# Optimization experiments

Measured on AMD Instinct MI355X. Metric: run time of the kernel, lower is better.

Reference implementation:

```python
"""Hybrid bidirectional encoder block: parallel S5 state-space and FNet Fourier mixers with Griffin-style sigmoid-gated merge, SwiGLU FFN, adaLN conditioning.

Inputs:
  x (BATCH, SEQ, D_MODEL) float32 residual stream
  c (BATCH, D_MODEL) float32 per-sequence conditioning vector
  plus per-layer parameters stacked on a leading DEPTH axis.
Output: (BATCH, SEQ, D_MODEL).
"""
import math
import jax, jax.numpy as jnp
from jax import lax

D_MODEL = 2048
BATCH = 4
SEQ = 8192
DEPTH = 1

S5_WIDTH = D_MODEL // 4
S5_GROUP = 16
S5_GROUPS = S5_WIDTH // S5_GROUP
S5_STATE = 64
N_DIR = 2
DT_MIN = 1e-3
DT_MAX = 1e-1
FNET_WIDTH = D_MODEL - S5_WIDTH
FNET_GROUP = 256
FNET_GROUPS = FNET_WIDTH // FNET_GROUP
IN_WIDTH = S5_WIDTH + FNET_WIDTH + 2 * D_MODEL
D_FF = -(-8 * D_MODEL // (3 * 256)) * 256
N_MOD = 6
EPS = 1e-6


def rms_norm(x, g):
    xf = x.astype(jnp.float32)
    y = xf * lax.rsqrt(jnp.mean(xf * xf, axis=-1, keepdims=True) + EPS)
    return (y * g.astype(jnp.float32)).astype(x.dtype)


def modulate(h, shift, scale):
    return h * (1.0 + scale[:, None, :]) + shift[:, None, :]


def _complex_combine(left, right):
    a1r, a1i, b1r, b1i = left
    a2r, a2i, b2r, b2i = right
    ar = a2r * a1r - a2i * a1i
    ai = a2r * a1i + a2i * a1r
    br = a2r * b1r - a2i * b1i + b2r
    bi = a2r * b1i + a2i * b1r + b2i
    return ar, ai, br, bi


def s5_direction(u, lam_re, lam_im, log_step, b_re, b_im, c_re, c_im, reverse):
    """One S5 scan direction.
    u: (B, S, G, Hg) float32; lam_*: (G, N); log_step: (G,); b_*: (G, N, Hg); c_*: (G, Hg, N).
    Returns Re(C state): (B, S, G, Hg)."""
    dt = jnp.exp(log_step)[:, None]
    mag = jnp.exp(lam_re * dt)
    ang = lam_im * dt
    lb_re = mag * jnp.cos(ang)
    lb_im = mag * jnp.sin(ang)
    den = lam_re * lam_re + lam_im * lam_im
    num_re = lb_re - 1.0
    num_im = lb_im
    coef_re = (num_re * lam_re + num_im * lam_im) / den
    coef_im = (num_im * lam_re - num_re * lam_im) / den
    bb_re = coef_re[..., None] * b_re - coef_im[..., None] * b_im
    bb_im = coef_re[..., None] * b_im + coef_im[..., None] * b_re
    bu_re = jnp.einsum('bsgh,gnh->bsgn', u, bb_re)
    bu_im = jnp.einsum('bsgh,gnh->bsgn', u, bb_im)
    a_re = jnp.broadcast_to(lb_re, bu_re.shape)
    a_im = jnp.broadcast_to(lb_im, bu_im.shape)
    _, _, st_re, st_im = lax.associative_scan(
        _complex_combine, (a_re, a_im, bu_re, bu_im), axis=1, reverse=reverse)
    return (jnp.einsum('bsgn,ghn->bsgh', st_re, c_re)
            - jnp.einsum('bsgn,ghn->bsgh', st_im, c_im))


def s5_branch(u_in, lam_re, lam_im, log_step, b_re, b_im, c_re, c_im, d_skip, w_glu):
    """u_in: (B, S, S5_WIDTH). Bidirectional S5 + D skip + GELU/GLU. Returns (B, S, S5_WIDTH)."""
    bsz, seq, _ = u_in.shape
    u = u_in.astype(jnp.float32).reshape(bsz, seq, S5_GROUPS, S5_GROUP)
    f32 = lambda t: t.astype(jnp.float32)
    y = d_skip.astype(jnp.float32).reshape(S5_GROUPS, S5_GROUP) * u
    for d in range(N_DIR):
        y = y + s5_direction(u, f32(lam_re[d]), f32(lam_im[d]), f32(log_step[d]),
                             f32(b_re[d]), f32(b_im[d]), f32(c_re[d]), f32(c_im[d]),
                             reverse=(d == 1))
    y = jax.nn.gelu(y.reshape(bsz, seq, S5_WIDTH)).astype(u_in.dtype)
    val, gate = jnp.split(y @ w_glu, 2, axis=-1)
    return val * jax.nn.sigmoid(gate)


def fnet_branch(u_in):
    """u_in: (B, S, FNET_WIDTH). Real part of orthonormal 2-D DFT over (positions, group channels)."""
    bsz, seq, _ = u_in.shape
    u = u_in.astype(jnp.float32).reshape(bsz, seq, FNET_GROUPS, FNET_GROUP)
    z = jnp.fft.fft2(u, axes=(1, 3), norm='ortho').real
    return z.reshape(bsz, seq, FNET_WIDTH).astype(u_in.dtype)


def setup_inputs(seed: int = 0) -> dict:
    key = jax.random.key(seed)
    ks = jax.random.split(key, 24)
    nrm = jax.random.normal

    def dense(k, shape, fan_in):
        return nrm(k, shape, jnp.float32) * (fan_in ** -0.5)

    L = DEPTH
    x = nrm(ks[0], (BATCH, SEQ, D_MODEL), jnp.float32)
    c = nrm(ks[1], (BATCH, D_MODEL), jnp.float32)
    w_ada = dense(ks[2], (L, D_MODEL, N_MOD * D_MODEL), D_MODEL)
    b_ada = 0.01 * nrm(ks[3], (L, N_MOD * D_MODEL), jnp.float32)
    norm_mix = 1.0 + 0.01 * nrm(ks[4], (L, D_MODEL), jnp.float32)
    w_in = dense(ks[5], (L, D_MODEL, IN_WIDTH), D_MODEL)
    sshape = (L, N_DIR, S5_GROUPS, S5_STATE)
    s5_lambda_re = -0.5 + 0.01 * nrm(ks[6], sshape, jnp.float32)
    s5_lambda_im = (jnp.pi * jnp.arange(S5_STATE, dtype=jnp.float32)
                    + 0.01 * nrm(ks[7], sshape, jnp.float32))
    s5_log_step = jax.random.uniform(ks[8], (L, N_DIR, S5_GROUPS), jnp.float32,
                                     math.log(DT_MIN), math.log(DT_MAX))
    bshape = (L, N_DIR, S5_GROUPS, S5_STATE, S5_GROUP)
    s5_b_re = dense(ks[9], bshape, 2 * S5_GROUP)
    s5_b_im = dense(ks[10], bshape, 2 * S5_GROUP)
    cshape = (L, N_DIR, S5_GROUPS, S5_GROUP, S5_STATE)
    s5_c_re = dense(ks[11], cshape, 2 * S5_STATE)
    s5_c_im = dense(ks[12], cshape, 2 * S5_STATE)
    s5_d = nrm(ks[13], (L, S5_WIDTH), jnp.float32)
    w_s5_glu = dense(ks[14], (L, S5_WIDTH, 2 * S5_WIDTH), S5_WIDTH)
    w_branch_s5 = dense(ks[15], (L, S5_WIDTH, D_MODEL), S5_WIDTH)
    w_branch_fnet = dense(ks[16], (L, FNET_WIDTH, D_MODEL), FNET_WIDTH)
    w_out = dense(ks[17], (L, D_MODEL, D_MODEL), D_MODEL)
    norm_ffn = 1.0 + 0.01 * nrm(ks[18], (L, D_MODEL), jnp.float32)
    w_ffn_in = dense(ks[19], (L, D_MODEL, 2 * D_FF), D_MODEL)
    w_ffn_out = dense(ks[20], (L, D_FF, D_MODEL), D_FF)
    norm_final = 1.0 + 0.01 * nrm(ks[21], (D_MODEL,), jnp.float32)
    return {"x": x, "c": c, "w_ada": w_ada, "b_ada": b_ada, "norm_mix": norm_mix,
            "w_in": w_in, "s5_lambda_re": s5_lambda_re, "s5_lambda_im": s5_lambda_im,
            "s5_log_step": s5_log_step, "s5_b_re": s5_b_re, "s5_b_im": s5_b_im,
            "s5_c_re": s5_c_re, "s5_c_im": s5_c_im, "s5_d": s5_d, "w_s5_glu": w_s5_glu,
            "w_branch_s5": w_branch_s5, "w_branch_fnet": w_branch_fnet, "w_out": w_out,
            "norm_ffn": norm_ffn, "w_ffn_in": w_ffn_in, "w_ffn_out": w_ffn_out,
            "norm_final": norm_final}


def reference(x, c, w_ada, b_ada, norm_mix, w_in, s5_lambda_re, s5_lambda_im, s5_log_step,
              s5_b_re, s5_b_im, s5_c_re, s5_c_im, s5_d, w_s5_glu, w_branch_s5, w_branch_fnet,
              w_out, norm_ffn, w_ffn_in, w_ffn_out, norm_final):
    c_act = jax.nn.silu(c)
    for l in range(DEPTH):
        mod = c_act @ w_ada[l] + b_ada[l]
        sh_m, sc_m, g_m, sh_f, sc_f, g_f = jnp.split(mod, N_MOD, axis=-1)

        h = modulate(rms_norm(x, norm_mix[l]), sh_m, sc_m)
        proj = h @ w_in[l]
        o1 = S5_WIDTH
        o2 = o1 + FNET_WIDTH
        o3 = o2 + D_MODEL
        y_s5 = s5_branch(proj[..., :o1], s5_lambda_re[l], s5_lambda_im[l], s5_log_step[l],
                         s5_b_re[l], s5_b_im[l], s5_c_re[l], s5_c_im[l], s5_d[l], w_s5_glu[l])
        y_fn = fnet_branch(proj[..., o1:o2])
        gate_s5 = jax.nn.sigmoid(proj[..., o2:o3])
        gate_fn = jax.nn.sigmoid(proj[..., o3:])
        merged = gate_s5 * (y_s5 @ w_branch_s5[l]) + gate_fn * (y_fn @ w_branch_fnet[l])
        x = x + g_m[:, None, :] * (merged @ w_out[l])

        h2 = modulate(rms_norm(x, norm_ffn[l]), sh_f, sc_f)
        a, b = jnp.split(h2 @ w_ffn_in[l], 2, axis=-1)
        x = x + g_f[:, None, :] * ((jax.nn.silu(a) * b) @ w_ffn_out[l])
    return rms_norm(x, norm_final)
```

## Files before the change

kernel.hip:

```cpp
#include <hip/hip_runtime.h>
#include <hip/hip_cooperative_groups.h>
#include <cstdio>
namespace cg = cooperative_groups;

#ifndef ONE_LAUNCH
#define ONE_LAUNCH 1
#endif

#define LAS __attribute__((address_space(3)))
typedef unsigned short bf16_t;
typedef short bf16x8 __attribute__((ext_vector_type(8)));
typedef float f32x4 __attribute__((ext_vector_type(4)));
typedef float f32x2 __attribute__((ext_vector_type(2)));
typedef unsigned u32x4 __attribute__((ext_vector_type(4)));
typedef unsigned u32x2 __attribute__((ext_vector_type(2)));

constexpr int NTHR = 512;
constexpr int MTOK = 32768, DM = 2048, SEQ = 8192, NB = 4;
constexpr int DFF = 5632;
constexpr int LDS_STAGE = 131072;
constexpr int LDS_BYTES = LDS_STAGE + 16;
constexpr int NPH = 14;

constexpr size_t al256(size_t x) { return (x + 255) & ~(size_t)255; }
// ... 18 lines not shown
constexpr size_t WS_KTAB  = WS_CDM + 512ull * 512 * 2;
constexpr size_t WS_TOEP  = WS_KTAB + 2ull * 32 * 64 * 256 * 4;
constexpr size_t WS_BST   = WS_TOEP + 32ull * 512 * 768 * 2;
constexpr size_t WS_H     = WS_BST + 32ull * 256 * 512 * 2;
constexpr size_t WS_A5    = WS_H + 32768ull * 2048 * 2;
constexpr size_t WS_SST   = WS_A5 + 32ull * 1024 * 768 * 2;
constexpr size_t WS_V     = WS_SST + 32ull * 1024 * 256 * 4;
constexpr size_t WS_Y5    = WS_H;
constexpr size_t WS_YS5   = WS_V + 16384ull * 3072 * 2 + 32768ull * 4096 * 2 + 16384ull * 2048 * 2;
constexpr size_t WS_GATES = WS_V + 16384ull * 3072 * 2;
constexpr size_t WS_UT    = WS_GATES + 32768ull * 4096 * 2;
constexpr size_t WS_YFN   = WS_UT;
constexpr size_t WS_ACT   = WS_GATES;
constexpr size_t WS_CSW   = WS_UT + 1536ull * 32768 * 2;
constexpr size_t WS_PBUF  = WS_UT;
constexpr size_t WS_END   = WS_CSW + 2ull * 2048 * 1536 * 2;
static_assert(WS_END <= (1ull << 30), "workspace map must fit 1 GiB");
static_assert(WS_YS5 == WS_UT + 16384ull * 2048 * 2 && WS_YS5 + 32768ull * 512 * 2 <= WS_CSW, "YS5 sits behind PBUF inside the UT region");
static_assert(32768ull * 5632 * 2 == 32768ull * 4096 * 2 + 1536ull * 32768 * 2, "ACT alias");

typedef __bf16 bf16x2_t __attribute__((ext_vector_type(2)));
__device__ __forceinline__ unsigned pk2(float lo, float hi) { const f32x2 v = {lo, hi}; const bf16x2_t r = __builtin_convertvector(v, bf16x2_t); return __builtin_bit_cast(unsigned, r); }
__device__ __forceinline__ float bflo(unsigned w) { return __uint_as_float(w << 16); }
__device__ __forceinline__ float bfhi(unsigned w) { return __uint_as_float(w & 0xffff0000u); }
__device__ __forceinline__ float bf1(bf16_t w) { return __uint_as_float(((unsigned)w) << 16); }
__device__ __forceinline__ float fsigmoid(float x) { return __builtin_amdgcn_rcpf(1.0f + __builtin_amdgcn_exp2f(-1.44269504f * x)); }
__device__ __forceinline__ float gelu_tanh(float y) { const float z = 1.5957691216f * (y + 0.044715f * y * y * y); return y * fsigmoid(z); }
__device__ __forceinline__ float wave_sum(float v) {
#pragma unroll
    for (int o = 1; o < 64; o <<= 1) v += __shfl_xor(v, o);
    return v;
}
__device__ __forceinline__ u32x4 pack8(const f32x4 a, const f32x4 b) { u32x4 w; w.x = pk2(a[0], a[1]); w.y = pk2(a[2], a[3]); w.z = pk2(b[0], b[1]); w.w = pk2(b[2], b[3]); return w; }
__device__ __forceinline__ void st16_wt(void* p, u32x4 v) { asm volatile("global_store_dwordx4 %0, %1, off sc1\n\ts_nop 1" :: "v"(p), "v"(v) : "memory"); }
__device__ __forceinline__ void st16_wt_nt(void* p, u32x4 v) { asm volatile("global_store_dwordx4 %0, %1, off sc1 nt\n\ts_nop 1" :: "v"(p), "v"(v) : "memory"); }

#define XB_TMO      128
#define XB_XCNT(j)  (256  + 64 * (j))
#define XB_XSUB(j)  (1280 + 64 * (j))
#define XB_XGEN(j)  (2304 + 64 * (j))
#define XB_TOP      3328
#define XB_TOPGEN   3392
#define XCD_BAR_WORDS 3456
#define XB_SPIN_CAP (1u << 18)
__device__ __forceinline__ unsigned xb_ld(unsigned* p)              { return __hip_atomic_load(p, __ATOMIC_RELAXED, __HIP_MEMORY_SCOPE_AGENT); }
__device__ __forceinline__ unsigned xb_add(unsigned* p, unsigned v) { return __hip_atomic_fetch_add(p, v, __ATOMIC_RELAXED, __HIP_MEMORY_SCOPE_AGENT); }
__device__ __forceinline__ unsigned xb_xcc_id() { return (unsigned)__builtin_amdgcn_s_getreg((3 << 11) | 20) & 0xFu; }
#define XB_SPIN(cond, bar) do { unsigned _sp = 0; while (cond) { __builtin_amdgcn_s_sleep(1); \
    if ((++_sp & 255u) == 0u) { if (xb_ld(&(bar)[XB_TMO])) break; if (_sp > XB_SPIN_CAP) { atomicAdd(&(bar)[XB_TMO], 1u); break; } } } } while (0)
struct XcdBarrier { unsigned* bar; unsigned x; volatile LAS unsigned* st; };
__device__ __forceinline__ XcdBarrier xcd_barrier_post(unsigned* bar, volatile LAS unsigned* st) {
    XcdBarrier b; b.bar = bar; b.x = xb_xcc_id(); b.st = st;
    if (threadIdx.x == 0) (void)xb_add(&bar[XB_XCNT(b.x)], 1u);
    return b;
}
__device__ __forceinline__ void xcd_barrier_complete(unsigned* bar, unsigned x, unsigned& nloc, unsigned& nx) {
    const unsigned G = gridDim.x * gridDim.y * gridDim.z;
    unsigned sum, cnt, mine, sp = 0u;
    for (;;) {
        sum = 0u; cnt = 0u; mine = 0u;
#pragma unroll
        for (unsigned j = 0; j < 16; ++j) { const unsigned c = xb_ld(&bar[XB_XCNT(j)]); sum += c; cnt += (c > 0u) ? 1u : 0u; mine = (j == x) ? c : mine; }
        if (sum == G) break;
        __builtin_amdgcn_s_sleep(1);
        if ((++sp & 255u) == 0u) { if (xb_ld(&bar[XB_TMO])) break; if (sp > XB_SPIN_CAP) { atomicAdd(&bar[XB_TMO], 1u); break; } }
    }
    nloc = mine > 0u ? mine : 1u; nx = cnt > 0u ? cnt : 1u;
}
// ... 126 lines not shown
        if (wr == 1) PG8_BAR;
    }
    PG8_WAIT_V(0);
    PG8_BAR;
#undef PG8_SA
#undef PG8_SB
#undef PG8_STAGE
#undef PG8_LDA
#undef PG8_LDB
#undef PG8_MMA
#undef PG8_WAIT_V
#undef PG8_WAIT_L
#undef PG8_BAR
#undef PG8_SCHED
}
}
using pg8::Unit;
typedef f32x4 Acc[2][2][4][2];

#define EPI_ROWLOOP for (int ai = 0; ai < 2; ++ai) _Pragma("unroll") for (int m = 0; m < 4; ++m)
#define EPI_ROW (u.pm * 256 + ai * 128 + wr * 64 + m * 16 + fr)

struct EpiInProj {
    static constexpr bool PERM = true;
    bf16_t* A5; bf16_t* GATES;
    __device__ __forceinline__ void operator()(const Acc& acc, const Unit& u, int wr, int wc, int fr, int fq) const {
        const int cw = wc * 32 + 8 * fq;
        if (u.pn < 2) {
#pragma unroll
            EPI_ROWLOOP { const int row = EPI_ROW;
#pragma unroll
                for (int bj = 0; bj < 2; ++bj) { const int col = u.pn * 256 + bj * 128 + cw; const int gq = col >> 4, h0 = col & 15;
                    bf16_t* dst = A5 + ((size_t)gq * 1024 + (row >> 5)) * 768 + (row & 31) * 16 + h0;
                    st16_wt(dst, pack8(acc[ai][bj][m][0], acc[ai][bj][m][1])); } }
        } else {
#pragma unroll
            EPI_ROWLOOP { const int row = EPI_ROW; bf16_t* rowp = GATES + (size_t)row * 4096 + (u.pn - 2) * 256 + cw;
#pragma unroll
                for (int bj = 0; bj < 2; ++bj) { f32x4 v0 = acc[ai][bj][m][0], v1 = acc[ai][bj][m][1];
#pragma unroll
                    for (int j = 0; j < 4; ++j) { v0[j] = fsigmoid(v0[j]); v1[j] = fsigmoid(v1[j]); }
                    st16_wt_nt(rowp + bj * 128, pack8(v0, v1)); } }
        }
    }
};
struct EpiBf16 {
    static constexpr bool PERM = true;
    bf16_t* O; int ldc;
    __device__ __forceinline__ void operator()(const Acc& acc, const Unit& u, int wr, int wc, int fr, int fq) const {
        const int cw = u.pn * 256 + wc * 32 + 8 * fq;
#pragma unroll
        EPI_ROWLOOP { bf16_t* rowp = O + (size_t)EPI_ROW * ldc + cw;
#pragma unroll
            for (int bj = 0; bj < 2; ++bj) st16_wt(rowp + bj * 128, pack8(acc[ai][bj][m][0], acc[ai][bj][m][1])); }
    }
};
struct EpiF32 {
    static constexpr bool PERM = false;
    float* C;
    __device__ __forceinline__ void operator()(const Acc& acc, const Unit& u, int wr, int wc, int fr, int fq) const {
        const int cw = u.pn * 256 + wc * 32 + 4 * fq;
#pragma unroll
        EPI_ROWLOOP { float* rowp = C + ((size_t)u.z * 1024 + EPI_ROW) * 256 + cw;
#pragma unroll
            for (int bj = 0; bj < 2; ++bj)
#pragma unroll
                for (int n = 0; n < 2; ++n) *(f32x4*)(rowp + bj * 128 + n * 16) = acc[ai][bj][m][n]; }
    }
};
struct EpiDFT {
    static constexpr bool PERM = true;
    bf16_t* V; const float* UNQ;
    __device__ __forceinline__ void operator()(const Acc& acc, const Unit& u, int wr, int wc, int fr, int fq) const {
        const float sc = 0.011048543456039806f;
        const int cw = wc * 32 + 8 * fq; const int b = u.z >> 2, part = u.z & 3;
        f32x4 nq[2][2];
#pragma unroll
        for (int bj = 0; bj < 2; ++bj) { const float* np = UNQ + (size_t)(part * 4 + b) * 1536 + u.pn * 256 + bj * 128 + cw; const float sg = (fr & 1) ? -1.f : 1.f;
            nq[bj][0] = *(const f32x4*)np * sg; nq[bj][1] = *(const f32x4*)(np + 4) * sg; }
#pragma unroll
        EPI_ROWLOOP { const int k = 2 * EPI_ROW + (part & 1);
            bf16_t* rowp = V + ((size_t)b * 4096 + k) * 3072 + (part >> 1) * 1536 + u.pn * 256 + cw;
#pragma unroll
            for (int bj = 0; bj < 2; ++bj) st16_wt(rowp + bj * 128, pack8((acc[ai][bj][m][0] + nq[bj][0]) * sc, (acc[ai][bj][m][1] + nq[bj][1]) * sc)); }
    }
};
struct EpiBf16Z {
    static constexpr bool PERM = true;
    bf16_t* O; int ldc;
    __device__ __forceinline__ void operator()(const Acc& acc, const Unit& u, int wr, int wc, int fr, int fq) const {
        const int cw = u.z * 256 + wc * 32 + 8 * fq;
#pragma unroll
        EPI_ROWLOOP { bf16_t* rowp = O + (size_t)EPI_ROW * ldc + cw;
#pragma unroll
            for (int bj = 0; bj < 2; ++bj) st16_wt(rowp + bj * 128, pack8(acc[ai][bj][m][0], acc[ai][bj][m][1])); }
    }
};
struct EpiMergePQ {
    static constexpr bool PERM = true;
    const bf16_t* PB; const bf16_t* G; bf16_t* MG;
    __device__ __forceinline__ void operator()(const Acc& acc, const Unit& u, int wr, int wc, int fr, int fq) const {
        const int cw = u.pn * 256 + wc * 32 + 8 * fq;
#pragma unroll
        for (int ai = 0; ai < 2; ++ai)
#pragma unroll
        for (int mh = 0; mh < 2; ++mh) {
            u32x4 pw[2][2], g1[2][2], g2[2][2];
#pragma unroll
            for (int mm = 0; mm < 2; ++mm) { const int m = 2 * mh + mm; const int r = EPI_ROW; const int b = r >> 12, k = r & 4095;
                const size_t t1 = (size_t)b * 8192 + k, t2 = (size_t)b * 8192 + ((8192 - k) & 8191);
#pragma unroll
                for (int bj = 0; bj < 2; ++bj) { const int col = cw + bj * 128;
                    pw[mm][bj] = *(const u32x4*)(PB + (size_t)r * 2048 + col); g1[mm][bj] = *(const u32x4*)(G + t1 * 4096 + col); g2[mm][bj] = *(const u32x4*)(G + t2 * 4096 + col); } }
            asm volatile("" ::: "memory");
#pragma unroll
            for (int mm = 0; mm < 2; ++mm) { const int m = 2 * mh + mm; const int r = EPI_ROW; const int b = r >> 12, k = r & 4095;
                const size_t t1 = (size_t)b * 8192 + k, t2 = (size_t)b * 8192 + ((8192 - k) & 8191);
#pragma unroll
                for (int bj = 0; bj < 2; ++bj) { const int col = cw + bj * 128; const u32x4 pq = pw[mm][bj], ga = g1[mm][bj], gb = g2[mm][bj];
                    const f32x4 p0 = {bflo(pq.x), bfhi(pq.x), bflo(pq.y), bfhi(pq.y)}, p1 = {bflo(pq.z), bfhi(pq.z), bflo(pq.w), bfhi(pq.w)};
                    const f32x4 a0 = {bflo(ga.x), bfhi(ga.x), bflo(ga.y), bfhi(ga.y)}, a1 = {bflo(ga.z), bfhi(ga.z), bflo(ga.w), bfhi(ga.w)};
                    const f32x4 c0 = {bflo(gb.x), bfhi(gb.x), bflo(gb.y), bfhi(gb.y)}, c1 = {bflo(gb.z), bfhi(gb.z), bflo(gb.w), bfhi(gb.w)};
                    const f32x4 q0 = acc[ai][bj][m][0], q1 = acc[ai][bj][m][1];
                    st16_wt(MG + t1 * 2048 + col, pack8(a0 * (p0 + q0) * 0.0625f, a1 * (p1 + q1) * 0.0625f));
                    if (k != 0) st16_wt(MG + t2 * 2048 + col, pack8(c0 * (p0 - q0) * 0.0625f, c1 * (p1 - q1) * 0.0625f)); } }
            asm volatile("" ::: "memory");
        }
    }
};
struct EpiS5Out {
    static constexpr bool PERM = true;
    bf16_t* Y5;
    __device__ __forceinline__ void operator()(const Acc& acc, const Unit& u, int wr, int wc, int fr, int fq) const {
        const int cw = u.pn * 256 + wc * 32 + 8 * fq;
#pragma unroll
        EPI_ROWLOOP { const int r = EPI_ROW; const int b = r >> 8, c = r & 255;
#pragma unroll
            for (int bj = 0; bj < 2; ++bj) { const int col = cw + bj * 128; const int t = col >> 4, h0 = col & 15;
                f32x4 v0 = acc[ai][bj][m][0], v1 = acc[ai][bj][m][1];
#pragma unroll
                for (int j = 0; j < 4; ++j) { v0[j] = gelu_tanh(v0[j]); v1[j] = gelu_tanh(v1[j]); }
                st16_wt(Y5 + (size_t)(b * 8192 + c * 32 + t) * 512 + u.z * 16 + h0, pack8(v0, v1)); } }
    }
};
template <int MODE> struct EpiGated {
    static constexpr bool PERM = true;
    bf16_t* O; int ldc;
    __device__ __forceinline__ void operator()(const Acc& acc, const Unit& u, int wr, int wc, int fr, int fq) const {
        const int cw = u.pn * 128 + wc * 32 + 8 * fq;
#pragma unroll
        EPI_ROWLOOP { bf16_t* rowp = O + (size_t)EPI_ROW * ldc + cw;
            f32x4 v0, v1;
#pragma unroll
            for (int j = 0; j < 4; ++j) {
                const float p0 = acc[ai][0][m][0][j], q0 = acc[ai][1][m][0][j], p1 = acc[ai][0][m][1][j], q1 = acc[ai][1][m][1][j];
                if (MODE == 0) { v0[j] = p0 * fsigmoid(q0); v1[j] = p1 * fsigmoid(q1); }
                else { v0[j] = p0 * fsigmoid(p0) * q0; v1[j] = p1 * fsigmoid(p1) * q1; } }
            st16_wt(rowp, pack8(v0, v1)); }
    }
};
template <bool ADD> struct EpiMerge {
    static constexpr bool PERM = true;
    const bf16_t* G; bf16_t* MG;
    __device__ __forceinline__ void operator()(const Acc& acc, const Unit& u, int wr, int wc, int fr, int fq) const {
        const int cw = u.pn * 256 + wc * 32 + 8 * fq;
#pragma unroll
        for (int ai = 0; ai < 2; ++ai) {
            u32x4 gw[4][2], ow[4][2];
#pragma unroll
            for (int m = 0; m < 4; ++m)
#pragma unroll
                for (int bj = 0; bj < 2; ++bj) { const int row = EPI_ROW; const int col = cw + bj * 128;
                    gw[m][bj] = *(const u32x4*)(G + (size_t)row * 4096 + col);
                    if (ADD) ow[m][bj] = *(const u32x4*)(MG + (size_t)row * 2048 + col); }
            asm volatile("" ::: "memory");
#pragma unroll
            for (int m = 0; m < 4; ++m)
#pragma unroll
                for (int bj = 0; bj < 2; ++bj) { const int row = EPI_ROW; const int col = cw + bj * 128; const u32x4 g4 = gw[m][bj];
                    f32x4 v0 = acc[ai][bj][m][0], v1 = acc[ai][bj][m][1];
                    v0[0] *= bflo(g4.x); v0[1] *= bfhi(g4.x); v0[2] *= bflo(g4.y); v0[3] *= bfhi(g4.y);
                    v1[0] *= bflo(g4.z); v1[1] *= bfhi(g4.z); v1[2] *= bflo(g4.w); v1[3] *= bfhi(g4.w);
                    if (ADD) { const u32x4 o4 = ow[m][bj];
                        v0[0] += bflo(o4.x); v0[1] += bfhi(o4.x); v0[2] += bflo(o4.y); v0[3] += bfhi(o4.y);
                        v1[0] += bflo(o4.z); v1[1] += bfhi(o4.z); v1[2] += bflo(o4.w); v1[3] += bfhi(o4.w); }
                    st16_wt(MG + (size_t)row * 2048 + col, pack8(v0, v1)); }
            asm volatile("" ::: "memory");
        }
    }
};
struct EpiResidB {
    static constexpr bool PERM = true;
    const bf16_t* X1B; bf16_t* X2B; const float* gate;
    __device__ __forceinline__ void operator()(const Acc& acc, const Unit& u, int wr, int wc, int fr, int fq) const {
        const int cw = u.pn * 256 + wc * 32 + 8 * fq; const int b = u.pm >> 5;
        f32x4 gv[2][2];
#pragma unroll
        for (int bj = 0; bj < 2; ++bj)
#pragma unroll
            for (int n = 0; n < 2; ++n) gv[bj][n] = *(const f32x4*)(gate + (size_t)b * 12288 + cw + bj * 128 + 4 * n);
#pragma unroll
        for (int ai = 0; ai < 2; ++ai) {
            u32x4 xw[4][2];
#pragma unroll
            for (int m = 0; m < 4; ++m)
#pragma unroll
                for (int bj = 0; bj < 2; ++bj) xw[m][bj] = *(const u32x4*)(X1B + (size_t)EPI_ROW * 2048 + cw + bj * 128);
            asm volatile("" ::: "memory");
#pragma unroll
            for (int m = 0; m < 4; ++m)
#pragma unroll
                for (int bj = 0; bj < 2; ++bj) { const u32x4 w = xw[m][bj];
                    f32x4 v0 = gv[bj][0] * acc[ai][bj][m][0], v1 = gv[bj][1] * acc[ai][bj][m][1];
                    v0[0] += bflo(w.x); v0[1] += bfhi(w.x); v0[2] += bflo(w.y); v0[3] += bfhi(w.y);
                    v1[0] += bflo(w.z); v1[1] += bfhi(w.z); v1[2] += bflo(w.w); v1[3] += bfhi(w.w);
                    st16_wt(X2B + (size_t)EPI_ROW * 2048 + cw + bj * 128, pack8(v0, v1)); }
            asm volatile("" ::: "memory");
        }
    }
};
struct EpiResidX {
    static constexpr bool PERM = true;
    const float* base; bf16_t* X1B; const float* gate; const float* gw; bf16_t* XS; float* SSQ;
    __device__ __forceinline__ void operator()(const Acc& acc, const Unit& u, int wr, int wc, int fr, int fq) const {
        const int cw = u.pn * 256 + wc * 32 + 8 * fq; const int b = u.pm >> 5;
        f32x4 gv[2][2], gx[2][2];
#pragma unroll
        for (int bj = 0; bj < 2; ++bj)
#pragma unroll
            for (int n = 0; n < 2; ++n) { gv[bj][n] = *(const f32x4*)(gate + (size_t)b * 12288 + cw + bj * 128 + 4 * n); gx[bj][n] = *(const f32x4*)(gw + (size_t)b * 2048 + cw + bj * 128 + 4 * n); }
#pragma unroll
        EPI_ROWLOOP { const int row = EPI_ROW; const size_t off = (size_t)row * 2048 + cw; float t = 0.f;
            f32x4 bs[2][2];
#pragma unroll
            for (int bj = 0; bj < 2; ++bj)
#pragma unroll
                for (int n = 0; n < 2; ++n) bs[bj][n] = *(const f32x4*)(base + off + bj * 128 + 4 * n);
            asm volatile("" ::: "memory");
#pragma unroll
            for (int bj = 0; bj < 2; ++bj) { const f32x4 x0 = bs[bj][0] + gv[bj][0] * acc[ai][bj][m][0], x1 = bs[bj][1] + gv[bj][1] * acc[ai][bj][m][1];
                t += (x0[0] * x0[0] + x0[1] * x0[1]) + (x0[2] * x0[2] + x0[3] * x0[3]) + (x1[0] * x1[0] + x1[1] * x1[1]) + (x1[2] * x1[2] + x1[3] * x1[3]);
                st16_wt(X1B + off + bj * 128, pack8(x0, x1));
                st16_wt(XS + off + bj * 128, pack8(x0 * gx[bj][0], x1 * gx[bj][1])); }
            t += __shfl_xor(t, 16); t += __shfl_xor(t, 32);
            if (fq == 0) SSQ[(size_t)row * 32 + u.pn * 4 + wc] = t;
            asm volatile("" ::: "memory"); }
    }
};
struct EpiSwiGLU {
    static constexpr bool PERM = true;
    bf16_t* O; const float* RSTD; const float* BIAS;
    __device__ __forceinline__ void operator()(const Acc& acc, const Unit& u, int wr, int wc, int fr, int fq) const {
        const int cw = u.pn * 128 + wc * 32 + 8 * fq; const int b = u.pm >> 5;
        f32x4 bia[2][2];
#pragma unroll
        for (int bj = 0; bj < 2; ++bj)
#pragma unroll
            for (int n = 0; n < 2; ++n) bia[bj][n] = *(const f32x4*)(BIAS + (size_t)b * 11264 + u.pn * 256 + bj * 128 + wc * 32 + 8 * fq + 4 * n);
        float rsv[2][4];
#pragma unroll
        EPI_ROWLOOP rsv[ai][m] = RSTD[EPI_ROW];
        asm volatile("" ::: "memory");
#pragma unroll
        EPI_ROWLOOP { const int row = EPI_ROW; const float rs = rsv[ai][m]; bf16_t* rowp = O + (size_t)row * DFF + cw;
            f32x4 v0, v1;
#pragma unroll
            for (int j = 0; j < 4; ++j) {
                const float p0 = rs * acc[ai][0][m][0][j] + bia[0][0][j], q0 = rs * acc[ai][1][m][0][j] + bia[1][0][j];
                const float p1 = rs * acc[ai][0][m][1][j] + bia[0][1][j], q1 = rs * acc[ai][1][m][1][j] + bia[1][1][j];
                v0[j] = p0 * fsigmoid(p0) * q0; v1[j] = p1 * fsigmoid(p1) * q1; }
            st16_wt_nt(rowp, pack8(v0, v1)); }
    }
};

struct Ctx {
    LAS unsigned char* lds; int tid, lane, wave, G, bid;
    const float *x, *c, *w_ada, *b_ada, *norm_mix, *w_in, *lam_re, *lam_im, *log_step, *b_re, *b_im, *c_re, *c_im, *s5_d, *w_glu, *w_bs5, *w_bfn, *w_out, *norm_ffn, *w_ffi, *w_ffo, *norm_final;
    float* out; unsigned char* ws;
};

__device__ __forceinline__ void p0_adaln(const Ctx& F) {
    LAS float* cact = (LAS float*)F.lds;
    LAS float* red = (LAS float*)(F.lds + 32768);
    float* mod = (float*)(F.ws + WS_MOD);
    for (int i = F.tid; i < 8192; i += NTHR) { const float v = F.c[i]; cact[i] = v / (1.0f + __expf(-v)); }
    __syncthreads();
    for (int chunk = F.bid; chunk < 256; chunk += F.G) {
        const int j0 = chunk * 48, q = F.tid % 12, rl = F.tid / 12;
        f32x4 a0 = {0.f, 0.f, 0.f, 0.f}, a1 = a0, a2 = a0, a3 = a0;
        if (rl < 42) {
#pragma unroll 7
            for (int k = rl; k < 2048; k += 42) { const f32x4 w = *(const f32x4*)(F.w_ada + (size_t)k * 12288 + j0 + 4 * q);
                a0 += cact[k] * w; a1 += cact[2048 + k] * w; a2 += cact[4096 + k] * w; a3 += cact[6144 + k] * w; }
            *(LAS f32x4*)(red + (rl * 4 + 0) * 48 + 4 * q) = a0; *(LAS f32x4*)(red + (rl * 4 + 1) * 48 + 4 * q) = a1;
            *(LAS f32x4*)(red + (rl * 4 + 2) * 48 + 4 * q) = a2; *(LAS f32x4*)(red + (rl * 4 + 3) * 48 + 4 * q) = a3;
        }
        __syncthreads();
        if (F.tid < 192) { const int b = F.tid / 48, j = F.tid % 48; float s = 0.f;
            for (int r = 0; r < 42; ++r) s += red[(r * 4 + b) * 48 + j];
            mod[b * 12288 + j0 + j] = s + F.b_ada[j0 + j]; }
        __syncthreads();
    }
}

// ... 208 lines not shown
        const int ch = row >> 2, b = row & 3;
        bf16_t* rp = UT + (size_t)ch * 32768 + b * 8192;
        float alt = 0.f;
#pragma unroll
        for (int i = 0; i < 16; ++i) { const u32x4 w = *(const u32x4*)(rp + (size_t)(F.lane + 64 * i) * 8);
            *(LAS u32x4*)(img + (F.lane + 64 * i) * 16) = w;
            alt += (bflo(w.x) - bfhi(w.x)) + (bflo(w.y) - bfhi(w.y)) + (bflo(w.z) - bfhi(w.z)) + (bflo(w.w) - bfhi(w.w)); }
        alt = wave_sum(alt);
        asm volatile("s_waitcnt vmcnt(0) lgkmcnt(0)" ::: "memory");
        if (F.lane == 0) { const float u2048 = bf1(*(const LAS bf16_t*)(img + 2048 * 2)), u6144 = bf1(*(const LAS bf16_t*)(img + 6144 * 2));
            vnyq[b * 1536 + ch] = alt * 0.011048543456039806f;
            unq[(0 * 4 + b) * 1536 + ch] = u2048 + u6144; unq[(1 * 4 + b) * 1536 + ch] = 0.f; unq[(2 * 4 + b) * 1536 + ch] = 0.f; unq[(3 * 4 + b) * 1536 + ch] = -(u2048 - u6144); }
        const float u4096 = bf1(*(const LAS bf16_t*)(img + 4096 * 2));
#pragma unroll
        for (int i = 0; i < 4; ++i) { const int j = F.lane + 64 * i;
            const u32x4 wa = *(const LAS u32x4*)(img + j * 16), wq = *(const LAS u32x4*)(img + 8192 + j * 16);
            const float a[8] = {bflo(wa.x), bfhi(wa.x), bflo(wa.y), bfhi(wa.y), bflo(wa.z), bfhi(wa.z), bflo(wa.w), bfhi(wa.w)};
            const float qv[8] = {bflo(wq.x), bfhi(wq.x), bflo(wq.y), bfhi(wq.y), bflo(wq.z), bfhi(wq.z), bflo(wq.w), bfhi(wq.w)};
            float ee[8], eo[8], oe[8], oo[8];
#pragma unroll
            for (int t = 0; t < 8; ++t) { const int n = 8 * j + t;
                const float c = bf1(*(const LAS bf16_t*)(img + ((8192 - n) & 8191) * 2)), pv = bf1(*(const LAS bf16_t*)(img + (4096 - n) * 2));
                if (n == 0) { ee[t] = a[t] + u4096; eo[t] = a[t] - u4096; oe[t] = 0.f; oo[t] = 0.f; }
                else { const float s1 = a[t] + c, d1 = a[t] - c, s2 = pv + qv[t], d2 = pv - qv[t]; ee[t] = s1 + s2; eo[t] = s1 - s2; oe[t] = d1 - d2; oo[t] = d1 + d2; } }
            u32x4 w0, w1, w2, w3;
            w0.x = pk2(ee[0], ee[1]); w0.y = pk2(ee[2], ee[3]); w0.z = pk2(ee[4], ee[5]); w0.w = pk2(ee[6], ee[7]);
            w1.x = pk2(eo[0], eo[1]); w1.y = pk2(eo[2], eo[3]); w1.z = pk2(eo[4], eo[5]); w1.w = pk2(eo[6], eo[7]);
            w2.x = pk2(oe[0], oe[1]); w2.y = pk2(oe[2], oe[3]); w2.z = pk2(oe[4], oe[5]); w2.w = pk2(oe[6], oe[7]);
            w3.x = pk2(oo[0], oo[1]); w3.y = pk2(oo[2], oo[3]); w3.z = pk2(oo[4], oo[5]); w3.w = pk2(oo[6], oo[7]);
            *(u32x4*)(rp + (size_t)j * 8) = w0; *(u32x4*)(rp + 2048 + (size_t)j * 8) = w1; *(u32x4*)(rp + 4096 + (size_t)j * 8) = w2; *(u32x4*)(rp + 6144 + (size_t)j * 8) = w3; }
        asm volatile("s_waitcnt lgkmcnt(0)" ::: "memory");
    }
}
__device__ __forceinline__ void p4_scan(const Ctx& F) {
    const int gt = F.bid * NTHR + F.tid; if (gt >= 16384) return;
    const int n = gt & 63, d = (gt >> 6) & 1, g = (gt >> 7) & 31, b = gt >> 12, dg = d * 32 + g;
    const float dt = expf(F.log_step[dg]); const float lr = F.lam_re[dg * 64 + n], li = F.lam_im[dg * 64 + n];
    const float pm = expf(lr * dt * 32.0f); float ps, pc; sincosf(li * dt * 32.0f, &ps, &pc); const float ar = pm * pc, ai = pm * ps;
    const float* sst = (const float*)(F.ws + WS_SST) + ((size_t)g * 1024 + b * 256) * 256 + d * 128 + n;
    bf16_t* a5 = (bf16_t*)(F.ws + WS_A5) + ((size_t)g * 1024 + b * 256) * 768 + 512 + d * 128 + n;
    float er = 0.f, ei = 0.f;
    for (int c0 = 0; c0 < 256; c0 += 32) { float sr[32], si[32];
#pragma unroll
        for (int j = 0; j < 32; ++j) { const int c = d == 0 ? (c0 + j) : (255 - c0 - j); sr[j] = sst[(size_t)c * 256]; si[j] = sst[(size_t)c * 256 + 64]; }
#pragma unroll
        for (int j = 0; j < 32; ++j) { const int c = d == 0 ? (c0 + j) : (255 - c0 - j);
            a5[(size_t)c * 768] = (bf16_t)(pk2(er, 0.f) & 0xffffu); a5[(size_t)c * 768 + 64] = (bf16_t)(pk2(ei, 0.f) & 0xffffu);
            const float nr = ar * er - ai * ei + sr[j], ni = ar * ei + ai * er + si[j]; er = nr; ei = ni; } }
}
__device__ __forceinline__ void p6_nyquist(const Ctx& F) {
    const int o = (F.bid - 32) * NTHR + F.tid; if (F.bid < 32 || o >= 8192) return;
    const int b = o >> 11, n = o & 2047;
    const float* vn = (const float*)(F.ws + WS_VNYQ) + b * 1536; const bf16_t* cwt = (const bf16_t*)(F.ws + WS_CSW) + (size_t)n * 1536; float s = 0.f;
    for (int c = 0; c < 1536; c += 8) { const u32x4 w = *(const u32x4*)(cwt + c); const f32x4 v0 = *(const f32x4*)(vn + c), v1 = *(const f32x4*)(vn + c + 4);
        s += (v0[0] * bflo(w.x) + v0[1] * bfhi(w.x)) + (v0[2] * bflo(w.y) + v0[3] * bfhi(w.y)) + (v1[0] * bflo(w.z) + v1[1] * bfhi(w.z)) + (v1[2] * bflo(w.w) + v1[3] * bfhi(w.w)); }
    const size_t tok = (size_t)b * 8192 + 4096;
    const float gt = bf1(((const bf16_t*)(F.ws + WS_GATES))[tok * 4096 + 2048 + n]);
    ((bf16_t*)(F.ws + WS_MG))[tok * 2048 + n] = (bf16_t)(pk2(gt * s * 0.0625f, 0.f) & 0xffffu);
}

struct Args { const float* in[22]; float* out; unsigned char* ws; int ph_lo, ph_hi; };

__global__ void __launch_bounds__(NTHR, 2) fwd_kernel(Args args) {
    extern __shared__ __attribute__((aligned(16))) unsigned char lds_raw[];
    cg::grid_group grid = cg::this_grid();
    Ctx F;
    F.lds = (LAS unsigned char*)lds_raw; F.tid = threadIdx.x; F.lane = F.tid & 63; F.wave = __builtin_amdgcn_readfirstlane(F.tid >> 6); F.G = gridDim.x; F.bid = blockIdx.x;
    F.x = args.in[0]; F.c = args.in[1]; F.w_ada = args.in[2]; F.b_ada = args.in[3]; F.norm_mix = args.in[4]; F.w_in = args.in[5];
// ... 13 lines not shown
    float* MOD = (float*)(ws + WS_MOD);
    bf16_t* H = (bf16_t*)(ws + WS_H); bf16_t* A5 = (bf16_t*)(ws + WS_A5); bf16_t* GATES = (bf16_t*)(ws + WS_GATES); bf16_t* UT = (bf16_t*)(ws + WS_UT);
    bf16_t* V = (bf16_t*)(ws + WS_V); bf16_t* YFN = (bf16_t*)(ws + WS_YFN); bf16_t* Y5 = (bf16_t*)(ws + WS_Y5); bf16_t* YS5 = (bf16_t*)(ws + WS_YS5);
    bf16_t* MG = (bf16_t*)(ws + WS_MG); bf16_t* ACT = (bf16_t*)(ws + WS_ACT);
    const bf16_t* WIN = (const bf16_t*)(ws + WS_WIN);

    if (IN(0)) {
        if (F.bid & 1) { p0_weights(F); __syncthreads(); }
        p0_adaln(F);
        for (int it = F.bid; it < 128; it += F.G) p0_s5_item(F, it);
        p0_dft(F);
        if (!(F.bid & 1)) p0_weights(F);
    }
    SEAM(0);
    if (IN(1)) {
        if (F.bid & 1) norm_rows<false, 2>(F, F.x, F.norm_mix, MOD + 0, MOD + 2048, H, nullptr);
        for (int it = F.bid; it < 1024; it += F.G) p1_toep_item(F, it);
        p1_ffn_mod(F);
        if (!(F.bid & 1)) norm_rows<false, 2>(F, F.x, F.norm_mix, MOD + 0, MOD + 2048, H, nullptr);
    }
    SEAM(1);
    if (IN(2)) {
        { pg8::Gemm g{H, WIN, 2048, 2048, 2048, 0, 0, 0xffff}; pg8::Order S; S.init(MTOK, 4608, 1, F.G, F.bid); EpiInProj E{A5, GATES}; pg8::gemm_phase(F.lds, g, S, E); }
        { pg8::Gemm g{WIN + (size_t)4608 * 2048, H, 2048, 2048, 2048, 0, 0, 0xffff}; pg8::Order S; S.init(1536, MTOK, 1, F.G, F.bid); EpiBf16 E{UT, MTOK}; pg8::gemm_phase(F.lds, g, S, E); }
    }
    SEAM(2);
    if (IN(3)) {
        { pg8::Gemm g{A5, (const bf16_t*)(ws + WS_BST), 768, 512, 512, 1024ull * 768 * 2, 256ull * 512 * 2, 0xffff}; pg8::Order S; S.init(1024, 256, 32, F.G, F.bid); EpiF32 E{(float*)(ws + WS_SST)}; pg8::gemm_phase(F.lds, g, S, E); }
        int kq = 256; asm volatile("" : "+s"(kq));
        { pg8::Gemm g{(const bf16_t*)(ws + WS_WBFN), (const bf16_t*)(ws + WS_CDM), 1536, 512, kq, 256ull * 2, 0, 0xffff}; pg8::Order S; S.init(2048, 256, 6, F.G, (F.bid + F.G - 128) % F.G);
          EpiBf16Z E{(bf16_t*)(ws + WS_CSW), 1536}; pg8::gemm_phase(F.lds, g, S, E); }
        { pg8::Gemm g{(const bf16_t*)(ws + WS_WBFN), (const bf16_t*)(ws + WS_CDM) + 256, 1536, 512, kq, 256ull * 2, 0, 0xffff}; pg8::Order S; S.init(2048, 256, 6, F.G, (F.bid + F.G - 128) % F.G);
          EpiBf16Z E{(bf16_t*)(ws + WS_CSW) + (size_t)2048 * 1536, 1536}; pg8::gemm_phase(F.lds, g, S, E); }
        p3_fold(F);
    }
    SEAM(3);
    if (IN(4)) {
        p4_scan(F);
        { pg8::Gemm g{(const bf16_t*)(ws + WS_DFTM), UT, 2048, MTOK, 2048, 2048ull * 2048 * 2, 2048ull * 2, 3}; pg8::Order S; S.init(2048, 1536, 16, F.G, F.bid); EpiDFT E{V, (const float*)(ws + WS_UNQ)}; pg8::gemm_phase(F.lds, g, S, E); }
    }
    SEAM(4);
    if (IN(5)) {
        { pg8::Gemm g{A5, (const bf16_t*)(ws + WS_TOEP), 768, 768, 768, 1024ull * 768 * 2, 512ull * 768 * 2, 0xffff}; pg8::Order S; S.init(1024, 512, 32, F.G, F.bid); EpiS5Out E{Y5}; pg8::gemm_phase(F.lds, g, S, E); }
        { pg8::Gemm g{V, (const bf16_t*)(ws + WS_CSW), 3072, 1536, 1536, 0, 0, 0xffff}; pg8::Order S; S.init(16384, 2048, 1, F.G, F.bid); EpiBf16 E{(bf16_t*)(ws + WS_PBUF), 2048}; pg8::gemm_phase(F.lds, g, S, E); }
    }
    SEAM(5);
    if (IN(6)) {
        { pg8::Gemm g{Y5, (const bf16_t*)(ws + WS_WGLU), 512, 512, 512, 0, 0, 0xffff}; pg8::Order S; S.init(MTOK, 1024, 1, F.G, F.bid); EpiGated<0> E{YS5, 512}; pg8::gemm_phase(F.lds, g, S, E); }
        p6_nyquist(F);
        { pg8::Gemm g{V + 1536, (const bf16_t*)(ws + WS_CSW) + (size_t)2048 * 1536, 3072, 1536, 1536, 0, 0, 0xffff}; pg8::Order S; S.init(16384, 2048, 1, F.G, F.bid); EpiMergePQ E{(const bf16_t*)(ws + WS_PBUF), GATES + 2048, MG}; pg8::gemm_phase(F.lds, g, S, E); }
    }
    SEAM(6);
    if (IN(7)) {
        { pg8::Gemm g{YS5, (const bf16_t*)(ws + WS_WBS5), 512, 512, 512, 0, 0, 0xffff}; pg8::Order S; S.init(MTOK, 2048, 1, F.G, F.bid); EpiMerge<true> E{GATES, MG}; pg8::gemm_phase(F.lds, g, S, E); }
    }
    SEAM(7);
    if (IN(9)) {
        pg8::Gemm g{MG, (const bf16_t*)(ws + WS_WOUT), 2048, 2048, 2048, 0, 0, 0xffff}; pg8::Order S; S.init(MTOK, 2048, 1, F.G, F.bid); EpiResidX E{F.x, (bf16_t*)F.out, MOD + 4096, (const float*)(ws + WS_GW), H, (float*)(ws + WS_SSQ)}; pg8::gemm_phase(F.lds, g, S, E);
    }
    SEAM(9);
    if (IN(10)) p10_rstd(F);
    SEAM(10);
    if (IN(11)) {
        pg8::Gemm g{H, (const bf16_t*)(ws + WS_WFFI), 2048, 2048, 2048, 0, 0, 0xffff}; pg8::Order S; S.init(MTOK, 11264, 1, F.G, F.bid); S.bres = (F.G == 256); EpiSwiGLU E{ACT, (const float*)(ws + WS_RSTD), (const float*)(ws + WS_BIAS)}; pg8::gemm_phase(F.lds, g, S, E);
    }
    SEAM(11);
    if (IN(12)) {
        pg8::Gemm g{ACT, (const bf16_t*)(ws + WS_WFFO), DFF, DFF, DFF, 0, 0, 0xffff}; pg8::Order S; S.init(MTOK, 2048, 1, F.G, F.bid); EpiResidB E{(const bf16_t*)F.out, MG, MOD + 10240}; pg8::gemm_phase(F.lds, g, S, E);
    }
    SEAM(12);
    if (IN(13)) final_norm(F, MG, F.norm_final, F.out);
// ... 30 lines not shown
```

Baseline: 3.905 ms.

## Overlap S5 scan with fold phase via handshake and use plain epilogue stores

Result: no change. 3.843 ms (-1.6%).

```diff
diff --git a/kernel.hip b/kernel.hip
--- a/kernel.hip
+++ b/kernel.hip
@@ -74,8 +74,6 @@
     return v;
 }
 __device__ __forceinline__ u32x4 pack8(const f32x4 a, const f32x4 b) { u32x4 w; w.x = pk2(a[0], a[1]); w.y = pk2(a[2], a[3]); w.z = pk2(b[0], b[1]); w.w = pk2(b[2], b[3]); return w; }
-__device__ __forceinline__ void st16_wt(void* p, u32x4 v) { asm volatile("global_store_dwordx4 %0, %1, off sc1\n\ts_nop 1" :: "v"(p), "v"(v) : "memory"); }
-__device__ __forceinline__ void st16_wt_nt(void* p, u32x4 v) { asm volatile("global_store_dwordx4 %0, %1, off sc1 nt\n\ts_nop 1" :: "v"(p), "v"(v) : "memory"); }
 
 #define XB_TMO      128
 #define XB_XCNT(j)  (256  + 64 * (j))
@@ -268,7 +266,7 @@
 #pragma unroll
                 for (int bj = 0; bj < 2; ++bj) { const int col = u.pn * 256 + bj * 128 + cw; const int gq = col >> 4, h0 = col & 15;
                     bf16_t* dst = A5 + ((size_t)gq * 1024 + (row >> 5)) * 768 + (row & 31) * 16 + h0;
-                    st16_wt(dst, pack8(acc[ai][bj][m][0], acc[ai][bj][m][1])); } }
+                    *(u32x4*)dst = pack8(acc[ai][bj][m][0], acc[ai][bj][m][1]); } }
         } else {
 #pragma unroll
             EPI_ROWLOOP { const int row = EPI_ROW; bf16_t* rowp = GATES + (size_t)row * 4096 + (u.pn - 2) * 256 + cw;
@@ -276,7 +274,7 @@
                 for (int bj = 0; bj < 2; ++bj) { f32x4 v0 = acc[ai][bj][m][0], v1 = acc[ai][bj][m][1];
 #pragma unroll
                     for (int j = 0; j < 4; ++j) { v0[j] = fsigmoid(v0[j]); v1[j] = fsigmoid(v1[j]); }
-                    st16_wt_nt(rowp + bj * 128, pack8(v0, v1)); } }
+                    __builtin_nontemporal_store(pack8(v0, v1), (u32x4*)(rowp + bj * 128)); } }
         }
     }
 };
@@ -288,7 +286,7 @@
 #pragma unroll
         EPI_ROWLOOP { bf16_t* rowp = O + (size_t)EPI_ROW * ldc + cw;
 #pragma unroll
-            for (int bj = 0; bj < 2; ++bj) st16_wt(rowp + bj * 128, pack8(acc[ai][bj][m][0], acc[ai][bj][m][1])); }
+            for (int bj = 0; bj < 2; ++bj) *(u32x4*)(rowp + bj * 128) = pack8(acc[ai][bj][m][0], acc[ai][bj][m][1]); }
     }
 };
 struct EpiF32 {
@@ -318,7 +316,7 @@
         EPI_ROWLOOP { const int k = 2 * EPI_ROW + (part & 1);
             bf16_t* rowp = V + ((size_t)b * 4096 + k) * 3072 + (part >> 1) * 1536 + u.pn * 256 + cw;
 #pragma unroll
-            for (int bj = 0; bj < 2; ++bj) st16_wt(rowp + bj * 128, pack8((acc[ai][bj][m][0] + nq[bj][0]) * sc, (acc[ai][bj][m][1] + nq[bj][1]) * sc)); }
+            for (int bj = 0; bj < 2; ++bj) *(u32x4*)(rowp + bj * 128) = pack8((acc[ai][bj][m][0] + nq[bj][0]) * sc, (acc[ai][bj][m][1] + nq[bj][1]) * sc); }
     }
 };
 struct EpiBf16Z {
@@ -329,7 +327,7 @@
 #pragma unroll
         EPI_ROWLOOP { bf16_t* rowp = O + (size_t)EPI_ROW * ldc + cw;
 #pragma unroll
-            for (int bj = 0; bj < 2; ++bj) st16_wt(rowp + bj * 128, pack8(acc[ai][bj][m][0], acc[ai][bj][m][1])); }
+            for (int bj = 0; bj < 2; ++bj) *(u32x4*)(rowp + bj * 128) = pack8(acc[ai][bj][m][0], acc[ai][bj][m][1]); }
     }
 };
 struct EpiMergePQ {
@@ -358,8 +356,8 @@
                     const f32x4 a0 = {bflo(ga.x), bfhi(ga.x), bflo(ga.y), bfhi(ga.y)}, a1 = {bflo(ga.z), bfhi(ga.z), bflo(ga.w), bfhi(ga.w)};
                     const f32x4 c0 = {bflo(gb.x), bfhi(gb.x), bflo(gb.y), bfhi(gb.y)}, c1 = {bflo(gb.z), bfhi(gb.z), bflo(gb.w), bfhi(gb.w)};
                     const f32x4 q0 = acc[ai][bj][m][0], q1 = acc[ai][bj][m][1];
-                    st16_wt(MG + t1 * 2048 + col, pack8(a0 * (p0 + q0) * 0.0625f, a1 * (p1 + q1) * 0.0625f));
-                    if (k != 0) st16_wt(MG + t2 * 2048 + col, pack8(c0 * (p0 - q0) * 0.0625f, c1 * (p1 - q1) * 0.0625f)); } }
+                    *(u32x4*)(MG + t1 * 2048 + col) = pack8(a0 * (p0 + q0) * 0.0625f, a1 * (p1 + q1) * 0.0625f);
+                    if (k != 0) *(u32x4*)(MG + t2 * 2048 + col) = pack8(c0 * (p0 - q0) * 0.0625f, c1 * (p1 - q1) * 0.0625f); } }
             asm volatile("" ::: "memory");
         }
     }
@@ -376,7 +374,7 @@
                 f32x4 v0 = acc[ai][bj][m][0], v1 = acc[ai][bj][m][1];
 #pragma unroll
                 for (int j = 0; j < 4; ++j) { v0[j] = gelu_tanh(v0[j]); v1[j] = gelu_tanh(v1[j]); }
-                st16_wt(Y5 + (size_t)(b * 8192 + c * 32 + t) * 512 + u.z * 16 + h0, pack8(v0, v1)); } }
+                *(u32x4*)(Y5 + (size_t)(b * 8192 + c * 32 + t) * 512 + u.z * 16 + h0) = pack8(v0, v1); } }
     }
 };
 template <int MODE> struct EpiGated {
@@ -392,7 +390,7 @@
                 const float p0 = acc[ai][0][m][0][j], q0 = acc[ai][1][m][0][j], p1 = acc[ai][0][m][1][j], q1 = acc[ai][1][m][1][j];
                 if (MODE == 0) { v0[j] = p0 * fsigmoid(q0); v1[j] = p1 * fsigmoid(q1); }
                 else { v0[j] = p0 * fsigmoid(p0) * q0; v1[j] = p1 * fsigmoid(p1) * q1; } }
-            st16_wt(rowp, pack8(v0, v1)); }
+            *(u32x4*)rowp = pack8(v0, v1); }
     }
 };
 template <bool ADD> struct EpiMerge {
@@ -420,7 +418,7 @@
                     if (ADD) { const u32x4 o4 = ow[m][bj];
                         v0[0] += bflo(o4.x); v0[1] += bfhi(o4.x); v0[2] += bflo(o4.y); v0[3] += bfhi(o4.y);
                         v1[0] += bflo(o4.z); v1[1] += bfhi(o4.z); v1[2] += bflo(o4.w); v1[3] += bfhi(o4.w); }
-                    st16_wt(MG + (size_t)row * 2048 + col, pack8(v0, v1)); }
+                    *(u32x4*)(MG + (size_t)row * 2048 + col) = pack8(v0, v1); }
             asm volatile("" ::: "memory");
         }
     }
@@ -450,7 +448,7 @@
                     f32x4 v0 = gv[bj][0] * acc[ai][bj][m][0], v1 = gv[bj][1] * acc[ai][bj][m][1];
                     v0[0] += bflo(w.x); v0[1] += bfhi(w.x); v0[2] += bflo(w.y); v0[3] += bfhi(w.y);
                     v1[0] += bflo(w.z); v1[1] += bfhi(w.z); v1[2] += bflo(w.w); v1[3] += bfhi(w.w);
-                    st16_wt(X2B + (size_t)EPI_ROW * 2048 + cw + bj * 128, pack8(v0, v1)); }
+                    *(u32x4*)(X2B + (size_t)EPI_ROW * 2048 + cw + bj * 128) = pack8(v0, v1); }
             asm volatile("" ::: "memory");
         }
     }
@@ -476,8 +474,8 @@
 #pragma unroll
             for (int bj = 0; bj < 2; ++bj) { const f32x4 x0 = bs[bj][0] + gv[bj][0] * acc[ai][bj][m][0], x1 = bs[bj][1] + gv[bj][1] * acc[ai][bj][m][1];
                 t += (x0[0] * x0[0] + x0[1] * x0[1]) + (x0[2] * x0[2] + x0[3] * x0[3]) + (x1[0] * x1[0] + x1[1] * x1[1]) + (x1[2] * x1[2] + x1[3] * x1[3]);
-                st16_wt(X1B + off + bj * 128, pack8(x0, x1));
-                st16_wt(XS + off + bj * 128, pack8(x0 * gx[bj][0], x1 * gx[bj][1])); }
+                *(u32x4*)(X1B + off + bj * 128) = pack8(x0, x1);
+                *(u32x4*)(XS + off + bj * 128) = pack8(x0 * gx[bj][0], x1 * gx[bj][1]); }
             t += __shfl_xor(t, 16); t += __shfl_xor(t, 32);
             if (fq == 0) SSQ[(size_t)row * 32 + u.pn * 4 + wc] = t;
             asm volatile("" ::: "memory"); }
@@ -505,7 +503,7 @@
                 const float p0 = rs * acc[ai][0][m][0][j] + bia[0][0][j], q0 = rs * acc[ai][1][m][0][j] + bia[1][0][j];
                 const float p1 = rs * acc[ai][0][m][1][j] + bia[0][1][j], q1 = rs * acc[ai][1][m][1][j] + bia[1][1][j];
                 v0[j] = p0 * fsigmoid(p0) * q0; v1[j] = p1 * fsigmoid(p1) * q1; }
-            st16_wt_nt(rowp, pack8(v0, v1)); }
+            __builtin_nontemporal_store(pack8(v0, v1), (u32x4*)rowp); }
     }
 };
 
@@ -780,8 +778,8 @@
         asm volatile("s_waitcnt lgkmcnt(0)" ::: "memory");
     }
 }
-__device__ __forceinline__ void p4_scan(const Ctx& F) {
-    const int gt = F.bid * NTHR + F.tid; if (gt >= 16384) return;
+__device__ __forceinline__ void p4_scan(const Ctx& F, int blk0) {
+    const int gt = (F.bid - blk0) * NTHR + F.tid; if (F.bid < blk0 || gt >= 16384) return;
     const int n = gt & 63, d = (gt >> 6) & 1, g = (gt >> 7) & 31, b = gt >> 12, dg = d * 32 + g;
     const float dt = expf(F.log_step[dg]); const float lr = F.lam_re[dg * 64 + n], li = F.lam_im[dg * 64 + n];
     const float pm = expf(lr * dt * 32.0f); float ps, pc; sincosf(li * dt * 32.0f, &ps, &pc); const float ar = pm * pc, ai = pm * ps;
@@ -861,11 +859,23 @@
           EpiBf16Z E{(bf16_t*)(ws + WS_CSW), 1536}; pg8::gemm_phase(F.lds, g, S, E); }
         { pg8::Gemm g{(const bf16_t*)(ws + WS_WBFN), (const bf16_t*)(ws + WS_CDM) + 256, 1536, 512, kq, 256ull * 2, 0, 0xffff}; pg8::Order S; S.init(2048, 256, 6, F.G, (F.bid + F.G - 128) % F.G);
           EpiBf16Z E{(bf16_t*)(ws + WS_CSW) + (size_t)2048 * 1536, 1536}; pg8::gemm_phase(F.lds, g, S, E); }
+        const bool scan_early = (F.G == 256);
+        unsigned* hand = (unsigned*)(ws + WS_BAR) + 64;
+        if (scan_early && F.bid < 128) {
+            asm volatile("s_waitcnt vmcnt(0)" ::: "memory"); __syncthreads();
+            if (F.tid == 0) { __builtin_amdgcn_fence(__ATOMIC_RELEASE, "agent"); asm volatile("s_waitcnt vmcnt(0)" ::: "memory"); (void)xb_add(hand, 1u); }
+        }
         p3_fold(F);
+        if (scan_early && F.bid >= 176 && F.bid < 208) {
+            if (F.tid == 0) { unsigned sp = 0u; while (xb_ld(hand) < 128u) { __builtin_amdgcn_s_sleep(2); if (++sp > (1u << 20)) break; }
+                __builtin_amdgcn_fence(__ATOMIC_ACQUIRE, "agent"); asm volatile("s_waitcnt vmcnt(0)" ::: "memory"); }
+            __syncthreads();
+            p4_scan(F, 176);
+        }
     }
     SEAM(3);
     if (IN(4)) {
-        p4_scan(F);
+        if (F.G != 256) p4_scan(F, 0);
         { pg8::Gemm g{(const bf16_t*)(ws + WS_DFTM), UT, 2048, MTOK, 2048, 2048ull * 2048 * 2, 2048ull * 2, 3}; pg8::Order S; S.init(2048, 1536, 16, F.G, F.bid); EpiDFT E{V, (const float*)(ws + WS_UNQ)}; pg8::gemm_phase(F.lds, g, S, E); }
     }
     SEAM(4);
```
